# Optimization experiments

Measured on AMD Instinct MI355X. Metric: run time of the kernel, lower is better.

## Reference

```python
import math, functools
import jax, jax.numpy as jnp
from jax import lax

D_MODEL = 1024
BATCH = 4
SEQ = 8192
DEPTH = 2

GRID_W = 64
CTX_LEN = 256
HEAD_DIM = 64
N_FREQ = HEAD_DIM // 4
ROPE_THETA = 10000.0
Q_BLOCK = 128
A_HEADS = 8
A_KV_HEADS = 2
LRU_WIDTH = 512
LRU_BLOCKS = 8
LRU_BW = LRU_WIDTH // LRU_BLOCKS
CONV_WIDTH = 4
LRU_C = 8.0
C_HEADS = 4
C_VDIM = 2 * HEAD_DIM
N_BRANCH = 3
BRANCH_W = 512
N_EXPERTS = 16
EC_FACTOR = 2
D_EXPERT = 2752
DN_ALPHA = (2 * DEPTH) ** 0.25
DN_BETA = (8 * DEPTH) ** -0.25
LN_EPS = 1e-5
RMS_EPS = 1e-6

A_Q = A_HEADS * HEAD_DIM
A_KV = A_KV_HEADS * HEAD_DIM
C_QK = C_HEADS * 2 * HEAD_DIM
C_V = C_HEADS * C_VDIM
SPLITS = (A_Q, A_KV, A_KV, LRU_WIDTH, LRU_WIDTH, C_QK, C_QK, C_V, N_BRANCH * D_MODEL)
SPLIT_IDX = tuple(sum(SPLITS[:i + 1]) for i in range(len(SPLITS) - 1))
D_IN = sum(SPLITS)


def layer_norm(x, g, b):
    xf = x.astype(jnp.float32)
    mu = jnp.mean(xf, -1, keepdims=True)
    var = jnp.mean(jnp.square(xf - mu), -1, keepdims=True)
    return ((xf - mu) * lax.rsqrt(var + LN_EPS)).astype(x.dtype) * g + b


def rms_norm(x, g):
    xf = x.astype(jnp.float32)
    return (xf * lax.rsqrt(jnp.mean(jnp.square(xf), -1, keepdims=True) + RMS_EPS)).astype(x.dtype) * g


def rope_tables(seq, dtype):
    rows = seq // GRID_W
    row = jnp.repeat(jnp.arange(rows, dtype=jnp.int32), GRID_W)
    col = jnp.tile(jnp.arange(GRID_W, dtype=jnp.int32), rows)
    inv = ROPE_THETA ** (-jnp.arange(N_FREQ, dtype=jnp.float32) / N_FREQ)
    ang = jnp.stack([row, col], -1).astype(jnp.float32)[..., None] * inv
    return jnp.cos(ang).astype(dtype), jnp.sin(ang).astype(dtype)


def apply_rope(x, cos, sin):
    b, s, h, _ = x.shape
    xr = x.reshape(b, s, h, 2, 2, N_FREQ)
    x1, x2 = xr[..., 0, :], xr[..., 1, :]
    cs, sn = cos[None, :, None], sin[None, :, None]
    out = jnp.stack([x1 * cs - x2 * sn, x2 * cs + x1 * sn], axis=-2)
    return out.reshape(x.shape)


def gqa_chunk(q, k, v):
    s = jnp.einsum("bqkgd,bnkd->bkgqn", q, k).astype(jnp.float32)
    p = jax.nn.softmax(s, axis=-1).astype(v.dtype)
    return jnp.einsum("bkgqn,bnkd->bqkgd", p, v)


def diff_chunk(q, k, v, lam):
    s = jnp.einsum("bqhjd,bnhjd->bhjqn", q, k).astype(jnp.float32)
    p = jax.nn.softmax(s, axis=-1)
    a = (p[:, :, 0] - lam * p[:, :, 1]).astype(v.dtype)
    return jnp.einsum("bhqn,bnhe->bqhe", a, v)


def blockwise(chunk_fn, q, *kv):
    b, s = q.shape[:2]
    qb = jnp.moveaxis(q.reshape((b, s // Q_BLOCK, Q_BLOCK) + q.shape[2:]), 1, 0)
    o = lax.map(lambda qi: chunk_fn(qi, *kv), qb)
    o = jnp.moveaxis(o, 0, 1)
    return o.reshape((b, s) + o.shape[3:])


def depthwise_conv(x, w, bias):
    left = CONV_WIDTH // 2
    y = lax.conv_general_dilated(
        x, w[:, None, :], window_strides=(1,), padding=[(left, CONV_WIDTH - 1 - left)],
        dimension_numbers=("NWC", "WIO", "NWC"), feature_group_count=x.shape[-1])
    return y + bias


def lru_gates(u, w_a, b_a, w_x, b_x, lam):
    ub = u.reshape(u.shape[:-1] + (LRU_BLOCKS, LRU_BW))
    r = jax.nn.sigmoid(jnp.einsum("btgi,gij->btgj", ub, w_a).reshape(u.shape) + b_a)
    i = jax.nn.sigmoid(jnp.einsum("btgi,gij->btgj", ub, w_x).reshape(u.shape) + b_x)
    log_a = -LRU_C * r.astype(jnp.float32) * jax.nn.softplus(-lam.astype(jnp.float32))
    a = jnp.exp(log_a)
    bterm = jnp.sqrt(-jnp.expm1(2.0 * log_a)) * (i * u).astype(jnp.float32)
    return a, bterm


def linear_scan(a, b, h0, reverse):
    if reverse:
        a, b = jnp.flip(a, 1), jnp.flip(b, 1)
    comb = lambda l, r: (l[0] * r[0], r[0] * l[1] + r[1])
    acum, hz = lax.associative_scan(comb, (a, b), axis=1)
    h = hz + acum * h0[:, None, :]
    return jnp.flip(h, 1) if reverse else h


def rglru(x, xc, conv_w, conv_b, w_a, b_a, w_x, b_x, lam, need_ctx):
    u = depthwise_conv(x, conv_w, conv_b)
    uc = depthwise_conv(xc, conv_w, conv_b)
    h0 = jnp.zeros((x.shape[0], x.shape[-1]), jnp.float32)
    hs_l, hs_c = [], []
    for d, rev in ((0, False), (1, True)):
        a_c, b_c = lru_gates(uc, w_a[d], b_a[d], w_x[d], b_x[d], lam[d])
        h_c = linear_scan(a_c, b_c, h0, rev)
        a_l, b_l = lru_gates(u, w_a[d], b_a[d], w_x[d], b_x[d], lam[d])
        hs_l.append(linear_scan(a_l, b_l, h_c[:, 0] if rev else h_c[:, -1], rev))
        hs_c.append(h_c)
    y = (hs_l[0] + hs_l[1]).astype(x.dtype)
    yc = (hs_c[0] + hs_c[1]).astype(x.dtype) if need_ctx else None
    return y, yc


def diff_post(y, g, lam_init):
    y = rms_norm(y, g) * (1.0 - lam_init)
    return y.reshape(y.shape[:2] + (-1,))


def merge_branches(ya, yb, yc, gm, w_branch, w_out):
    br = jnp.stack([ya, yb, yc], axis=-2)
    p = jnp.einsum("btni,nid->btnd", br, w_branch)
    gates = jax.nn.sigmoid(gm.reshape(gm.shape[:-1] + (N_BRANCH, D_MODEL)))
    return jnp.sum(gates * p, axis=-2) @ w_out


def token_mixer(h, hc, cos, sin, w_in, a_q_norm, a_k_norm, conv_w, conv_b, lw_a, lb_a, lw_x, lb_x,
                llam, diff_lambda, diff_subln, w_branch, w_out, lam_init, need_ctx):
    b, s, _ = h.shape
    lc = hc.shape[1]
    grp = A_HEADS // A_KV_HEADS
    scale = HEAD_DIM ** -0.5
    qa, ka, va, xb, gb, qc, kc, vc, gm = jnp.split(h @ w_in, SPLIT_IDX, axis=-1)
    qa_c, ka_c, va_c, xb_c, gb_c, qc_c, kc_c, vc_c, gm_c = jnp.split(hc @ w_in, SPLIT_IDX, axis=-1)

    qa = apply_rope(rms_norm(qa.reshape(b, s, A_HEADS, HEAD_DIM), a_q_norm), cos, sin) * scale
    ka = apply_rope(rms_norm(ka.reshape(b, s, A_KV_HEADS, HEAD_DIM), a_k_norm), cos, sin)
    ka_c = rms_norm(ka_c.reshape(b, lc, A_KV_HEADS, HEAD_DIM), a_k_norm)
    va_c = va_c.reshape(b, lc, A_KV_HEADS, HEAD_DIM)
    ka_all = jnp.concatenate([ka_c, ka], axis=1)
    va_all = jnp.concatenate([va_c, va.reshape(b, s, A_KV_HEADS, HEAD_DIM)], axis=1)
    ya = blockwise(gqa_chunk, qa.reshape(b, s, A_KV_HEADS, grp, HEAD_DIM), ka_all, va_all)
    ya = ya.reshape(b, s, A_Q)

    hb, hb_c = rglru(xb, xb_c, conv_w, conv_b, lw_a, lb_a, lw_x, lb_x, llam, need_ctx)
    yb = hb * jax.nn.gelu(gb)

    lq1, lk1, lq2, lk2 = diff_lambda.astype(jnp.float32)
    lam = jnp.exp(jnp.sum(lq1 * lk1)) - jnp.exp(jnp.sum(lq2 * lk2)) + lam_init
    qc = apply_rope(qc.reshape(b, s, 2 * C_HEADS, HEAD_DIM), cos, sin).reshape(b, s, C_HEADS, 2, HEAD_DIM) * scale
    kc = apply_rope(kc.reshape(b, s, 2 * C_HEADS, HEAD_DIM), cos, sin).reshape(b, s, C_HEADS, 2, HEAD_DIM)
    kc_c = kc_c.reshape(b, lc, C_HEADS, 2, HEAD_DIM)
    vc_c = vc_c.reshape(b, lc, C_HEADS, C_VDIM)
    kc_all = jnp.concatenate([kc_c, kc], axis=1)
    vc_all = jnp.concatenate([vc_c, vc.reshape(b, s, C_HEADS, C_VDIM)], axis=1)
    yc = diff_post(blockwise(functools.partial(diff_chunk, lam=lam), qc, kc_all, vc_all), diff_subln, lam_init)

    o = merge_branches(ya, yb, yc, gm, w_branch, w_out)
    if not need_ctx:
        return o, None

    qa_c = rms_norm(qa_c.reshape(b, lc, A_HEADS, HEAD_DIM), a_q_norm) * scale
    ya_c = gqa_chunk(qa_c.reshape(b, lc, A_KV_HEADS, grp, HEAD_DIM), ka_c, va_c).reshape(b, lc, A_Q)
    yb_c = hb_c * jax.nn.gelu(gb_c)
    qc_c = qc_c.reshape(b, lc, C_HEADS, 2, HEAD_DIM) * scale
    yc_c = diff_post(diff_chunk(qc_c, kc_c, vc_c, lam), diff_subln, lam_init)
    oc = merge_branches(ya_c, yb_c, yc_c, gm_c, w_branch, w_out)
    return o, oc


def expert_choice(h, w_router, w_gate, w_up, w_down):
    b, n, d = h.shape
    cap = EC_FACTOR * n // N_EXPERTS
    aff = jax.nn.softmax((h @ w_router).astype(jnp.float32), axis=-1)
    vals, idx = lax.top_k(jnp.swapaxes(aff, 1, 2), cap)
    flat_idx = idx.reshape(b, -1)
    xg = jax.vmap(lambda hb, ib: hb[ib])(h, flat_idx).reshape(b, N_EXPERTS, cap, d)
    act = jax.nn.silu(jnp.einsum("becd,edf->becf", xg, w_gate)) * jnp.einsum("becd,edf->becf", xg, w_up)
    out = jnp.einsum("becf,efd->becd", act, w_down) * vals[..., None].astype(h.dtype)
    return jax.vmap(lambda ob, ib: jnp.zeros((n, d), h.dtype).at[ib].add(ob))(out.reshape(b, -1, d), flat_idx)


def setup_inputs(seed: int = 0) -> dict:
    key = jax.random.key(seed)
    ks = jax.random.split(key, 32)
    L, D, E, F = DEPTH, D_MODEL, N_EXPERTS, D_EXPERT
    nrm = lambda k, shape, sd: jax.random.normal(k, shape, jnp.float32) * sd
    u = jax.random.uniform(ks[13], (L, 2, LRU_WIDTH), jnp.float32, 0.9, 0.999)
    a = u ** (1.0 / LRU_C)
    return {
        "x": nrm(ks[0], (BATCH, SEQ, D), 1.0),
        "c": nrm(ks[1], (BATCH, D), 1.0),
        "ctx": nrm(ks[2], (BATCH, CTX_LEN, D), 1.0),
        "c_ctx": nrm(ks[3], (D,), 1.0),
        "w_ada": nrm(ks[4], (L, D, 6 * D), 0.5 * D ** -0.5),
        "b_ada": nrm(ks[5], (L, 6 * D), 0.02),
        "w_in": nrm(ks[6], (L, D, D_IN), D ** -0.5),
        "a_q_norm": 1.0 + nrm(ks[7], (L, HEAD_DIM), 0.02),
        "a_k_norm": 1.0 + nrm(ks[8], (L, HEAD_DIM), 0.02),
        "lru_conv_w": nrm(ks[9], (L, CONV_WIDTH, LRU_WIDTH), CONV_WIDTH ** -0.5),
        "lru_conv_b": nrm(ks[10], (L, LRU_WIDTH), 0.02),
        "lru_w_a": nrm(ks[11], (L, 2, LRU_BLOCKS, LRU_BW, LRU_BW), LRU_BW ** -0.5),
        "lru_b_a": nrm(ks[12], (L, 2, LRU_WIDTH), 0.02),
        "lru_w_x": nrm(ks[14], (L, 2, LRU_BLOCKS, LRU_BW, LRU_BW), LRU_BW ** -0.5),
        "lru_b_x": nrm(ks[15], (L, 2, LRU_WIDTH), 0.02),
        "lru_lambda": jnp.log(a) - jnp.log1p(-a),
        "diff_lambda": nrm(ks[16], (L, 4, HEAD_DIM), 0.1),
        "diff_subln": 1.0 + nrm(ks[17], (L, C_VDIM), 0.02),
        "w_branch": nrm(ks[18], (L, N_BRANCH, BRANCH_W, D), BRANCH_W ** -0.5 * DN_BETA),
        "w_out": nrm(ks[19], (L, D, D), D ** -0.5 * DN_BETA),
        "ln1_g": 1.0 + nrm(ks[20], (L, D), 0.02),
        "ln1_b": nrm(ks[21], (L, D), 0.02),
        "w_router": nrm(ks[22], (L, D, E), D ** -0.5),
        "w_gate": nrm(ks[23], (L, E, D, F), D ** -0.5),
        "w_up": nrm(ks[24], (L, E, D, F), D ** -0.5),
        "w_down": nrm(ks[25], (L, E, F, D), F ** -0.5 * DN_BETA),
        "ln2_g": 1.0 + nrm(ks[26], (L, D), 0.02),
# ... rest of the reference not shown
```

## Files before the change

### kernel.hip

```cpp
#include <hip/hip_runtime.h>
#include <hip/hip_bf16.h>
#include <cstdio>
#include <cstdint>
#include <cmath>

#ifndef MK_PER_PHASE
#define MK_PER_PHASE 0
#endif

constexpr int D = 1024, NB = 4, SEQ = 8192, CTX = 256, DEPTH = 2;
constexpr int T = NB * SEQ;
constexpr int TC = NB * CTX;
constexpr int R = T + TC;
constexpr int KVL = CTX + SEQ;
constexpr int DIN = 6400;
constexpr int NE = 16, FF = 2752, FFP = 2816, CAP = 1024, CAPC = 32;
constexpr int EROWS = 4352;
constexpr int MROWS = NE * EROWS;
constexpr float LN_EPS = 1e-5f, RMS_EPS = 1e-6f;
constexpr float DN_ALPHA = 1.41421356237309515f;
constexpr float WSC_GU = 32.0f, WSC_D = 128.0f;
constexpr float C2 = 0.125f * 1.4426950408889634f;

constexpr size_t al256(size_t x) { return (x + 255) & ~(size_t)255; }
// ... 585 lines not shown
  float*wsf=(float*)(shm+LDS_WS)+wid*64;
  const bf16*ksrc=Kh+(long)lane*kp+wid*8;
  const bf16*vsrc=Vh+(long)(16*(wid&3)+(lane>>2))*vp+(wid>>2)*32+(lane&3)*8;
  const unsigned kdst=lds0+LDS_K+wid*1024, vdst=lds0+LDS_V+wid*1024;
  #define DMA_K(t,slot) glds16(ksrc+(long)(t)*KVBLK*kp,(unsigned)__builtin_amdgcn_readfirstlane(kdst+(slot)))
  #define DMA_V(t,slot) glds16(vsrc+(long)(t)*KVBLK*vp,(unsigned)__builtin_amdgcn_readfirstlane(vdst+(slot)))
  const int vb0=(int)(lds0+LDS_V)+((lane>>4)&1)*32+(lane&3)*8+(4*hi+((lane&15)>>2))*64;
  const char*Kbase=shm+LDS_K; bf16x8 kf[8];
  const lds_cptr shm3=(lds_cptr)shm; const lds_cptr kp0=shm3+LDS_K+hi*1024+r32*16; const lds_cptr vp0=shm3+LDS_V+((lane>>4)&1)*32+(lane&3)*8+(4*hi+((lane&15)>>2))*64;
  DMA_K(0,0);DMA_V(0,0);DMA_K(1,SLOTB);
  bf16x8 qr[4];
  #pragma unroll
  for(int d0=0;d0<4;++d0)qr[d0]=*reinterpret_cast<const bf16x8*>(&Qw[(long)r32*qp+d0*16+hi*8]);
  float mhat=0.f,l_reg=0.f;f32x16 o[2];o[0]=f32x16{};o[1]=f32x16{};f32x16 negm=f32x16{};asm volatile("":"+v"(negm));
  #define CMASK(P0,P1,t) do{}while(0)
  bool resc=false;
  #define START(P0,P1) do{ resc=false; if constexpr(!NOMAX){ const float rm=rowmax(P0,P1); \
    { const float dl=rm; mhat=fadd_s(mhat,dl); \
      _Pragma("unroll") for(int r=0;r<16;++r){P0[r]=fsub_s(P0[r],dl);P1[r]=fsub_s(P1[r],dl);} \
      _Pragma("unroll") for(int r=0;r<16;++r)negm[r]=-mhat; asm volatile("":"+v"(negm)); } } \
    _Pragma("unroll") for(int r=0;r<16;++r)P0[r]=__builtin_amdgcn_exp2f(P0[r]); }while(0)
  #define RESC() do{ if(resc){ asm volatile("s_waitcnt lgkmcnt(0)":::"memory"); \
      _Pragma("unroll") for(int d_=0;d_<2;++d_) _Pragma("unroll") for(int r=0;r<16;++r)o[d_][r]*=wsf[crow(r,hi)]; } }while(0)
  f32x16 pA0,pA1,pB0,pB1;
  int sl_prev=0,sl_cur=0,sl_next=SLOTB;
  #define ROT() do{sl_prev=sl_cur;sl_cur=sl_next;sl_next=(sl_next==(NSLOT-1)*SLOTB)?0:sl_next+SLOTB;}while(0)
  DMA_K(2,2*SLOTB);
  WAIT_BAR(3);
  qkt(pA0,pA1,Kbase,qr,negm,r32,hi);asm volatile("s_nop 15\n\ts_nop 7":"+v"(pA0),"+v"(pA1));CMASK(pA0,pA1,0);
  START(pA0,pA1);
  _Pragma("unroll") for(int r=0;r<16;++r)pA1[r]=__builtin_amdgcn_exp2f(pA1[r]);
  WAIT_BAR(0);
  DMA_K(3,0);DMA_V(1,SLOTB);
  ROT();
  kload8(kf,kp0+sl_cur);
  WAIT_BAR(2);
  s16x4 vlo[8],vhi[8]; u32x4 pw0,pw1,pw2,pw3;
  #define PKW(P,B) cvtpk_s(P[B],P[B+1])
  #define PAF(k) __builtin_bit_cast(bf16x8,pw##k)
  #define VFR(i) (bf16x8){vlo[i][0],vlo[i][1],vlo[i][2],vlo[i][3],vhi[i][0],vhi[i][1],vhi[i][2],vhi[i][3]}
  #define PIN(x) asm volatile("":"+v"(x))
  #define MX3(a,b,c) __builtin_fmaxf(__builtin_fmaxf((a),(b)),(c))
  #define GAPA(MF,A0,A1,A2,A3,W0,W1,PW) do{ MF; sacc+=A0; sacc+=A1; sacc+=A2; sacc+=A3; PIN(sacc); W0; W1; PIN(PW); SBAR(); }while(0)
  #define EX(v) __builtin_amdgcn_exp2f(v)
  #define GAPB(MF,X,B) do{ MF; X[B]=EX(X[B]); X[B+1]=EX(X[B+1]); X[B+2]=EX(X[B+2]); X[B+3]=EX(X[B+3]); PIN(X); SBAR(); }while(0)
  #define VRD(i) do{ vlo[i]=vtr(vp_+(((i)>>2)*4096+((i)&3)*1024)); vhi[i]=vtr(vp_+(((i)>>2)*4096+((i)&3)*1024+512)); }while(0)
  #define KRD(G,j) do{ if(G){ kload2(kf,kp0+sl_next,j); SBAR(); } }while(0)
  #define STEP(C0,C1,P0,P1,t,GK,GV,GL) do{ SBAR(); \
    const lds_cptr vp_=vp0+sl_prev; \
    VRD(0); SBAR(); float sacc=(P0[0]+P0[1]); \
    GAPA(C0=__builtin_amdgcn_mfma_f32_32x32x16_bf16(kf[0],qr[0],negm,0,0,0), P0[2],P0[3],P0[4],P0[5],     pw0[0]=PKW(P0,0), pw0[1]=PKW(P0,2), pw0); \
    VRD(4); SBAR(); GAPA(C1=__builtin_amdgcn_mfma_f32_32x32x16_bf16(kf[1],qr[0],negm,0,0,0), P0[6],P0[7],P0[8],P0[9],     pw0[2]=PKW(P0,4), pw0[3]=PKW(P0,6), pw0); \
    VRD(1); SBAR(); GAPA(C0=__builtin_amdgcn_mfma_f32_32x32x16_bf16(kf[2],qr[1],C0,0,0,0),   P0[10],P0[11],P0[12],P0[13], pw1[0]=PKW(P0,8), pw1[1]=PKW(P0,10), pw1); \
    VRD(5); SBAR(); GAPA(C1=__builtin_amdgcn_mfma_f32_32x32x16_bf16(kf[3],qr[1],C1,0,0,0),   P0[14],P0[15],P1[0],P1[1],   pw1[2]=PKW(P0,12),pw1[3]=PKW(P0,14), pw1); \
    VRD(2); SBAR(); GAPA(C0=__builtin_amdgcn_mfma_f32_32x32x16_bf16(kf[4],qr[2],C0,0,0,0),   P1[2],P1[3],P1[4],P1[5],     pw2[0]=PKW(P1,0), pw2[1]=PKW(P1,2), pw2); \
    VRD(6); SBAR(); GAPA(C1=__builtin_amdgcn_mfma_f32_32x32x16_bf16(kf[5],qr[2],C1,0,0,0),   P1[6],P1[7],P1[8],P1[9],     pw2[2]=PKW(P1,4), pw2[3]=PKW(P1,6), pw2); \
    VRD(3); SBAR(); GAPA(C0=__builtin_amdgcn_mfma_f32_32x32x16_bf16(kf[6],qr[3],C0,0,0,0),   P1[10],P1[11],P1[12],P1[13], pw3[0]=PKW(P1,8), pw3[1]=PKW(P1,10), pw3); \
    VRD(7); SBAR(); GAPA(C1=__builtin_amdgcn_mfma_f32_32x32x16_bf16(kf[7],qr[3],C1,0,0,0),   P1[14],P1[15],0.f,0.f,       pw3[2]=PKW(P1,12),pw3[3]=PKW(P1,14), pw3); \
    l_reg+=sacc; \
    if(GK){DMA_K((t)+3,sl_cur);} if(GV){DMA_V((t)+1,sl_next);} \
    CMASK(C0,C1,t); \
    if constexpr(!NOMAX){ float a=MX3(C0[0],C0[1],C1[0]),b=MX3(C0[2],C0[3],C1[1]); a=MX3(a,C1[2],C1[3]); \
      _Pragma("unroll") for(int r=4;r<16;r+=4){a=MX3(a,C0[r],C0[r+1]);b=MX3(b,C0[r+2],C0[r+3]);a=MX3(a,C1[r],C1[r+1]);b=MX3(b,C1[r+2],C1[r+3]);} \
      float rm=__builtin_fmaxf(a,b); { auto rr=__builtin_amdgcn_permlane32_swap(__float_as_uint(rm),__float_as_uint(rm),false,false); rm=__builtin_fmaxf(__uint_as_float(rr[0]),__uint_as_float(rr[1])); } \
      resc=false; \
      if(__builtin_expect(__any(rm>(float)THRL),0)){ const float dl=__builtin_fmaxf(rm,0.f); mhat+=dl; \
        _Pragma("unroll") for(int r=0;r<16;++r){C0[r]-=dl;C1[r]-=dl;} \
        _Pragma("unroll") for(int r=0;r<16;++r)negm[r]=-mhat; asm volatile("":"+v"(negm)); \
        const float f=__builtin_amdgcn_exp2f(-dl); l_reg*=f; if(hi==0)wsf[r32]=f; resc=true; } } \
    SBAR(); \
    GAPB(o[0]=__builtin_amdgcn_mfma_f32_32x32x16_bf16(PAF(0),VFR(0),o[0],0,0,0), C0,0); \
    GAPB(o[1]=__builtin_amdgcn_mfma_f32_32x32x16_bf16(PAF(0),VFR(4),o[1],0,0,0), C0,4); \
    KRD(GL,0); GAPB(o[0]=__builtin_amdgcn_mfma_f32_32x32x16_bf16(PAF(1),VFR(1),o[0],0,0,0), C0,8); \
    KRD(GL,1); GAPB(o[1]=__builtin_amdgcn_mfma_f32_32x32x16_bf16(PAF(1),VFR(5),o[1],0,0,0), C0,12); \
    KRD(GL,2); GAPB(o[0]=__builtin_amdgcn_mfma_f32_32x32x16_bf16(PAF(2),VFR(2),o[0],0,0,0), C1,0); \
    KRD(GL,3); GAPB(o[1]=__builtin_amdgcn_mfma_f32_32x32x16_bf16(PAF(2),VFR(6),o[1],0,0,0), C1,4); \
    GAPB(o[0]=__builtin_amdgcn_mfma_f32_32x32x16_bf16(PAF(3),VFR(3),o[0],0,0,0), C1,8); \
    GAPB(o[1]=__builtin_amdgcn_mfma_f32_32x32x16_bf16(PAF(3),VFR(7),o[1],0,0,0), C1,12); \
    }while(0)
  int t=1;
  #undef CMASK
  #define CMASK(P0,P1,t) do{}while(0)
  for(;t+5<NT;t+=2){
    STEP(pB0,pB1,pA0,pA1,t,true,true,true);     WAIT_BAR(2); RESC(); ROT();
    STEP(pA0,pA1,pB0,pB1,t+1,true,true,true);   WAIT_BAR(2); RESC(); ROT();
  }
  #undef CMASK
  #define CMASK(P0,P1,t) do{}while(0)
  #define ENDW(tt) do{ if((tt)+3<NT){WAIT_BAR(2);} else if((tt)+2<NT){WAIT_BAR(1);} else {WAIT_BAR(0);} }while(0)
  for(;t+1<NT;t+=2){
    STEP(pB0,pB1,pA0,pA1,t,(t+3<NT),(t+1<NT),(t+1<NT));       ENDW(t);   RESC(); ROT();
    STEP(pA0,pA1,pB0,pB1,t+1,(t+4<NT),(t+2<NT),(t+2<NT));     ENDW(t+1); RESC(); ROT();
  }
  STEP(pB0,pB1,pA0,pA1,NT-1,false,false,false); RESC();
  { float sacc=pB0[0]+pB0[1]; _Pragma("unroll") for(int r=2;r<16;++r)sacc+=pB0[r]; _Pragma("unroll") for(int r=0;r<16;++r)sacc+=pB1[r]; l_reg+=sacc;
    pw0=(u32x4){PKW(pB0,0),PKW(pB0,2),PKW(pB0,4),PKW(pB0,6)};pw1=(u32x4){PKW(pB0,8),PKW(pB0,10),PKW(pB0,12),PKW(pB0,14)};pw2=(u32x4){PKW(pB1,0),PKW(pB1,2),PKW(pB1,4),PKW(pB1,6)};pw3=(u32x4){PKW(pB1,8),PKW(pB1,10),PKW(pB1,12),PKW(pB1,14)};
    SBAR(); pv(o,vb0+sl_cur,PAF(0),PAF(1),PAF(2),PAF(3)); }
  #undef PKW
  #undef PAF
  #undef VFR
  #undef PIN
  #undef MX3
  #undef GAPA
  #undef GAPB
  #undef EX
  #undef VRD
  #undef KRD
  #undef STEP
  #undef ENDW
  {auto rr=__builtin_amdgcn_permlane32_swap(__float_as_uint(l_reg),__float_as_uint(l_reg),false,false);l_reg=__uint_as_float(rr[0])+__uint_as_float(rr[1]);}
  if(hi==0)wsf[32+r32]=l_reg;asm volatile("s_waitcnt lgkmcnt(0)":::"memory");
  float rli[16];
  #pragma unroll
  for(int r=0;r<16;++r)rli[r]=__builtin_amdgcn_rcpf(wsf[32+crow(r,hi)]);
  bf16*Ow=Ou+(long)(wid*QBLK)*op;
  { bf16*stg=(bf16*)(shm+LDS_OST)+wid*2048;
    #pragma unroll
    for(int r=0;r<16;++r){const int orow=crow(r,hi);
      #pragma unroll
      for(int d0=0;d0<2;++d0)stg[orow*64+d0*32+r32]=__float2bfloat16(o[d0][r]*rli[r]);}
    asm volatile("s_waitcnt lgkmcnt(0)":::"memory");
    #pragma unroll
    for(int i=0;i<4;++i){const int row=i*8+(lane>>3),ch=lane&7; const u32x4 v=*(const u32x4*)(stg+row*64+ch*8); ATTN_STORE16(Ow+(long)row*op+ch*8,v);} }
  asm volatile("s_waitcnt lgkmcnt(0)\n\ts_barrier":::"memory");
  #undef DMA_K
  #undef DMA_V
  #undef CMASK
  #undef START
  #undef RESC
  #undef ROT
}

constexpr int U2_K=0, U2_V=4*SLOTB, U2_WS=8*SLOTB, U2_OST=U2_WS+NW*64*4;
__device__ __forceinline__ void attn_unit2(const bf16*Qu,int qp,const bf16*__restrict__ Kh,int kp,const bf16*__restrict__ Vh,int vp,bf16*Ou,int op,int NT,char*shm,int tid_in){
  int tid_=tid_in; asm volatile("":"+v"(tid_));
  const int tid=tid_,lane=tid&63,r32=lane&31,hi=lane>>5; const int wid=__builtin_amdgcn_readfirstlane(tid>>6);
  const bf16*Qw=Qu+(long)(wid*64)*qp;
  const unsigned lds0=(unsigned)(uintptr_t)shm;
  float*wsf=(float*)(shm+U2_WS)+wid*64;
  const bf16*ksrc=Kh+(long)lane*kp+wid*8;
  const bf16*vsrc=Vh+(long)(16*(wid&3)+(lane>>2))*vp+(wid>>2)*32+(lane&3)*8;
  const unsigned kdst=lds0+U2_K+wid*1024, vdst=lds0+U2_V+wid*1024;
  #define DMA_K(t,slot) glds16(ksrc+(long)(t)*KVBLK*kp,(unsigned)__builtin_amdgcn_readfirstlane(kdst+(slot)))
  #define DMA_V(t,slot) glds16(vsrc+(long)(t)*KVBLK*vp,(unsigned)__builtin_amdgcn_readfirstlane(vdst+(slot)))
  const lds_cptr shm3=(lds_cptr)shm; const lds_cptr kp0=shm3+U2_K+hi*1024+r32*16; const lds_cptr vp0=shm3+U2_V+((lane>>4)&1)*32+(lane&3)*8+(4*hi+((lane&15)>>2))*64;
  DMA_K(0,0);DMA_V(0,0);DMA_K(1,SLOTB);DMA_V(1,SLOTB);DMA_K(2,2*SLOTB);DMA_V(2,2*SLOTB);
  bf16x8 qa[4],qb[4];
  #pragma unroll
  for(int d0=0;d0<4;++d0){qa[d0]=*reinterpret_cast<const bf16x8*>(&Qw[(long)r32*qp+d0*16+hi*8]);qb[d0]=*reinterpret_cast<const bf16x8*>(&Qw[(long)(32+r32)*qp+d0*16+hi*8]);}
  float la=0.f,lb=0.f; f32x16 oa[2],ob[2]; oa[0]=f32x16{};oa[1]=f32x16{};ob[0]=f32x16{};ob[1]=f32x16{};
  asm volatile("s_waitcnt vmcnt(0) lgkmcnt(0)\n\ts_barrier":::"memory");
  int sl_cur=0,sl_n1=SLOTB,sl_n3=3*SLOTB;
  bf16x8 kf[8]; kload8(kf,kp0);
  for(int t=0;t<NT;++t){
    if(t>0){ if(t+2<NT) asm volatile("s_waitcnt vmcnt(2) lgkmcnt(0)\n\ts_barrier":::"memory"); else asm volatile("s_waitcnt vmcnt(0) lgkmcnt(0)\n\ts_barrier":::"memory"); }
    if(t+3<NT){DMA_K(t+3,sl_n3);DMA_V(t+3,sl_n3);}
    f32x16 a0,a1,b0,b1; const f32x16 z16=f32x16{};
    #pragma unroll
    for(int d0=0;d0<4;++d0){ a0=__builtin_amdgcn_mfma_f32_32x32x16_bf16(kf[2*d0],qa[d0],d0==0?z16:a0,0,0,0); a1=__builtin_amdgcn_mfma_f32_32x32x16_bf16(kf[2*d0+1],qa[d0],d0==0?z16:a1,0,0,0); }
    SBAR();
    const lds_cptr vq=vp0+sl_cur; s16x4 vlo[8],vhi[8];
    #pragma unroll
    for(int i=0;i<8;++i){ vlo[i]=vtr(vq+((i>>2)*4096+(i&3)*1024)); vhi[i]=vtr(vq+((i>>2)*4096+(i&3)*1024+512)); }
    SBAR();
    #define X4(P,B) do{ P[B]=__builtin_amdgcn_exp2f(P[B]); P[B+1]=__builtin_amdgcn_exp2f(P[B+1]); P[B+2]=__builtin_amdgcn_exp2f(P[B+2]); P[B+3]=__builtin_amdgcn_exp2f(P[B+3]); asm volatile("":"+v"(P)); SBAR(); }while(0)
    b0=__builtin_amdgcn_mfma_f32_32x32x16_bf16(kf[0],qb[0],z16,0,0,0); X4(a0,0);
    b1=__builtin_amdgcn_mfma_f32_32x32x16_bf16(kf[1],qb[0],z16,0,0,0); X4(a0,4);
    b0=__builtin_amdgcn_mfma_f32_32x32x16_bf16(kf[2],qb[1],b0,0,0,0);  X4(a0,8);
    b1=__builtin_amdgcn_mfma_f32_32x32x16_bf16(kf[3],qb[1],b1,0,0,0);  X4(a0,12);
    b0=__builtin_amdgcn_mfma_f32_32x32x16_bf16(kf[4],qb[2],b0,0,0,0);  X4(a1,0);
    b1=__builtin_amdgcn_mfma_f32_32x32x16_bf16(kf[5],qb[2],b1,0,0,0);  X4(a1,4);
    b0=__builtin_amdgcn_mfma_f32_32x32x16_bf16(kf[6],qb[3],b0,0,0,0);  X4(a1,8);
    b1=__builtin_amdgcn_mfma_f32_32x32x16_bf16(kf[7],qb[3],b1,0,0,0);  X4(a1,12);
    #define VF(i) (bf16x8){vlo[i][0],vlo[i][1],vlo[i][2],vlo[i][3],vhi[i][0],vhi[i][1],vhi[i][2],vhi[i][3]}
    float sa=0.f,sb=0.f;
    #pragma unroll
    for(int r=0;r<16;++r) sa+=a0[r]+a1[r];
    u32x4 pa[4],pb[4];
    pa[0]=(u32x4){cvtpk_s(a0[0],a0[1]),cvtpk_s(a0[2],a0[3]),cvtpk_s(a0[4],a0[5]),cvtpk_s(a0[6],a0[7])}; pa[1]=(u32x4){cvtpk_s(a0[8],a0[9]),cvtpk_s(a0[10],a0[11]),cvtpk_s(a0[12],a0[13]),cvtpk_s(a0[14],a0[15])};
    pa[2]=(u32x4){cvtpk_s(a1[0],a1[1]),cvtpk_s(a1[2],a1[3]),cvtpk_s(a1[4],a1[5]),cvtpk_s(a1[6],a1[7])}; pa[3]=(u32x4){cvtpk_s(a1[8],a1[9]),cvtpk_s(a1[10],a1[11]),cvtpk_s(a1[12],a1[13]),cvtpk_s(a1[14],a1[15])};
    SBAR();
    #define PVA(ks,d0) oa[d0]=__builtin_amdgcn_mfma_f32_32x32x16_bf16(__builtin_bit_cast(bf16x8,pa[ks]),VF((ks)+4*(d0)),oa[d0],0,0,0)
    #define PVB(ks,d0) ob[d0]=__builtin_amdgcn_mfma_f32_32x32x16_bf16(__builtin_bit_cast(bf16x8,pb[ks]),VF((ks)+4*(d0)),ob[d0],0,0,0)
    PVA(0,0); X4(b0,0); PVA(0,1); X4(b0,4); PVA(1,0); X4(b0,8); PVA(1,1); X4(b0,12);
    PVA(2,0); X4(b1,0); PVA(2,1); X4(b1,4); PVA(3,0); X4(b1,8); PVA(3,1); X4(b1,12);
    #pragma unroll
    for(int r=0;r<16;++r) sb+=b0[r]+b1[r];
    pb[0]=(u32x4){cvtpk_s(b0[0],b0[1]),cvtpk_s(b0[2],b0[3]),cvtpk_s(b0[4],b0[5]),cvtpk_s(b0[6],b0[7])}; pb[1]=(u32x4){cvtpk_s(b0[8],b0[9]),cvtpk_s(b0[10],b0[11]),cvtpk_s(b0[12],b0[13]),cvtpk_s(b0[14],b0[15])};
    pb[2]=(u32x4){cvtpk_s(b1[0],b1[1]),cvtpk_s(b1[2],b1[3]),cvtpk_s(b1[4],b1[5]),cvtpk_s(b1[6],b1[7])}; pb[3]=(u32x4){cvtpk_s(b1[8],b1[9]),cvtpk_s(b1[10],b1[11]),cvtpk_s(b1[12],b1[13]),cvtpk_s(b1[14],b1[15])};
    la+=sa; lb+=sb;
    SBAR();
    if(t+1<NT) kload8(kf,kp0+sl_n1);
    PVB(0,0); PVB(0,1); PVB(1,0); PVB(1,1); PVB(2,0); PVB(2,1); PVB(3,0); PVB(3,1);
    SBAR();
    #undef X4
    #undef VF
    #undef PVA
    #undef PVB
    sl_cur=(sl_cur==3*SLOTB)?0:sl_cur+SLOTB; sl_n1=(sl_n1==3*SLOTB)?0:sl_n1+SLOTB; sl_n3=(sl_n3==3*SLOTB)?0:sl_n3+SLOTB;
  }
  bf16*stg=(bf16*)(shm+U2_OST)+wid*2048;
  #pragma unroll
  for(int blk=0;blk<2;++blk){ float l_reg=blk?lb:la; const f32x16 o0=blk?ob[0]:oa[0], o1=blk?ob[1]:oa[1];
    {auto rr=__builtin_amdgcn_permlane32_swap(__float_as_uint(l_reg),__float_as_uint(l_reg),false,false);l_reg=__uint_as_float(rr[0])+__uint_as_float(rr[1]);}
    if(hi==0)wsf[32+r32]=l_reg;asm volatile("s_waitcnt lgkmcnt(0)":::"memory");
    float rli[16];
    #pragma unroll
    for(int r=0;r<16;++r)rli[r]=__builtin_amdgcn_rcpf(wsf[32+crow(r,hi)]);
    #pragma unroll
    for(int r=0;r<16;++r){const int orow=crow(r,hi); stg[orow*64+r32]=__float2bfloat16(o0[r]*rli[r]); stg[orow*64+32+r32]=__float2bfloat16(o1[r]*rli[r]);}
    asm volatile("s_waitcnt lgkmcnt(0)":::"memory");
    bf16*Ow=Ou+(long)(wid*64+blk*32)*op;
    #pragma unroll
    for(int i=0;i<4;++i){const int row=i*8+(lane>>3),ch=lane&7; const u32x4 v=*(const u32x4*)(stg+row*64+ch*8); ATTN_STORE16(Ow+(long)row*op+ch*8,v);}
    asm volatile("s_waitcnt lgkmcnt(0)":::"memory"); }
  asm volatile("s_waitcnt lgkmcnt(0)\n\ts_barrier":::"memory");
  #undef DMA_K
  #undef DMA_V
}
constexpr int V2_LDS_K=0, V2_LDS_V=3*8192, V2_LDS_WS=V2_LDS_V+3*16384, V2_LDS_OST=V2_LDS_WS+NW*64*4, V2_LDS_BYTES=V2_LDS_OST+NW*4096;
__device__ __forceinline__ void qkt0(f32x16&p0,f32x16&p1,const char*Kslot,const bf16x8*qr,int r32,int hi){
  const char*kb=Kslot+hi*1024+r32*16; const f32x16 z=f32x16{};
  #pragma unroll
  for(int d0=0;d0<4;++d0){
    const bf16x8 b0=*reinterpret_cast<const bf16x8*>(kb+d0*2048);
    const bf16x8 b1=*reinterpret_cast<const bf16x8*>(kb+d0*2048+512);
    if(d0==0){p0=__builtin_amdgcn_mfma_f32_32x32x16_bf16(b0,qr[0],z,0,0,0);p1=__builtin_amdgcn_mfma_f32_32x32x16_bf16(b1,qr[0],z,0,0,0);}
    else{p0=__builtin_amdgcn_mfma_f32_32x32x16_bf16(b0,qr[d0],p0,0,0,0);p1=__builtin_amdgcn_mfma_f32_32x32x16_bf16(b1,qr[d0],p1,0,0,0);}}
}
__device__ __forceinline__ void pv4(f32x16*o,int vb,bf16x8 pa0,bf16x8 pa1,bf16x8 pa2,bf16x8 pa3){
  #pragma unroll
  for(int d0=0;d0<4;++d0){s16x4 lo[4],hi[4];
    #pragma unroll
    for(int ks=0;ks<4;++ks){
      asm volatile("ds_read_b64_tr_b16 %0,%1 offset:%c2":"=&v"(lo[ks]):"v"(vb),"i"(d0*4096+ks*1024):"memory");
      asm volatile("ds_read_b64_tr_b16 %0,%1 offset:%c2":"=&v"(hi[ks]):"v"(vb),"i"(d0*4096+ks*1024+512):"memory");}
    asm volatile("s_waitcnt lgkmcnt(0)":::"memory");SBAR();
    #define PK(k) (bf16x8){lo[k][0],lo[k][1],lo[k][2],lo[k][3],hi[k][0],hi[k][1],hi[k][2],hi[k][3]}
    o[d0]=__builtin_amdgcn_mfma_f32_32x32x16_bf16(pa0,PK(0),o[d0],0,0,0);
    o[d0]=__builtin_amdgcn_mfma_f32_32x32x16_bf16(pa1,PK(1),o[d0],0,0,0);
    o[d0]=__builtin_amdgcn_mfma_f32_32x32x16_bf16(pa2,PK(2),o[d0],0,0,0);
    o[d0]=__builtin_amdgcn_mfma_f32_32x32x16_bf16(pa3,PK(3),o[d0],0,0,0);
    #undef PK
  }
}
template<int THRL,bool NOMAX=false> __device__ __forceinline__ void attn_unit_v128(const bf16*Qu,int qp,const bf16*__restrict__ Kh,int kp,const bf16*__restrict__ Vh,int vp,bf16*Ou,int op,int NT,char*shm,int tid_in){
  int tid_=tid_in; asm volatile("":"+v"(tid_));
  const int tid=tid_,lane=tid&63,r32=lane&31,hi=lane>>5; const int wid=__builtin_amdgcn_readfirstlane(tid>>6);
  const bf16*Qw=Qu+(long)(wid*QBLK)*qp;
  const unsigned lds0=(unsigned)(uintptr_t)shm;
  float*wsf=(float*)(shm+V2_LDS_WS)+wid*64;
  const bf16*ksrc=Kh+(long)lane*kp+wid*8;
  const bf16*vsrc=Vh+(long)(16*(wid&3)+(lane>>2))*vp+(wid>>2)*32+(lane&3)*8;
  const unsigned kdst=lds0+V2_LDS_K+wid*1024, vdst=lds0+V2_LDS_V+wid*1024;
  #define DMA_K(t,slot) glds16(ksrc+(long)(t)*KVBLK*kp,(unsigned)__builtin_amdgcn_readfirstlane(kdst+(slot)))
  #define DMA_V(t,slot) do{ glds16(vsrc+(long)(t)*KVBLK*vp,(unsigned)__builtin_amdgcn_readfirstlane(vdst+2*(slot))); glds16(vsrc+64+(long)(t)*KVBLK*vp,(unsigned)__builtin_amdgcn_readfirstlane(vdst+2*(slot)+8192)); }while(0)
  const int vb0=(int)(lds0+V2_LDS_V)+((lane>>4)&1)*32+(lane&3)*8+(4*hi+((lane&15)>>2))*64;
  const char*Kbase=shm+V2_LDS_K; bf16x8 kf[8];
  const lds_cptr shm3=(lds_cptr)shm; const lds_cptr kp0=shm3+V2_LDS_K+hi*1024+r32*16; const lds_cptr vp0=shm3+V2_LDS_V+((lane>>4)&1)*32+(lane&3)*8+(4*hi+((lane&15)>>2))*64;
  DMA_K(0,0);DMA_V(0,0);DMA_K(1,SLOTB);
  bf16x8 qr[4];
  #pragma unroll
  for(int d0=0;d0<4;++d0)qr[d0]=*reinterpret_cast<const bf16x8*>(&Qw[(long)r32*qp+d0*16+hi*8]);
  float mhat=0.f,l_reg=0.f;f32x16 o[4];o[0]=f32x16{};o[1]=f32x16{};o[2]=f32x16{};o[3]=f32x16{};
  const f32x16 zero16=f32x16{};
  bool resc=false;
  #define START(P0,P1) do{ resc=false; if constexpr(NOMAX){ _Pragma("unroll") for(int r=0;r<16;++r){P0[r]=__builtin_amdgcn_exp2f(P0[r]);} } \
    else { const float rm=rowmax(P0,P1); mhat=rm; _Pragma("unroll") for(int r=0;r<16;++r){P0[r]=__builtin_amdgcn_exp2f(fsub_s(P0[r],mhat));} } }while(0)
  #define RESC() do{ if(resc){ asm volatile("s_waitcnt lgkmcnt(0)":::"memory"); \
      _Pragma("unroll") for(int d_=0;d_<4;++d_) _Pragma("unroll") for(int r=0;r<16;++r)o[d_][r]*=wsf[crow(r,hi)]; } }while(0)
  f32x16 pA0,pA1,pB0,pB1;
  int sl_prev=0,sl_cur=0,sl_next=SLOTB;
  #define ROT() do{sl_prev=sl_cur;sl_cur=sl_next;sl_next=(sl_next==(NSLOT-1)*SLOTB)?0:sl_next+SLOTB;}while(0)
  DMA_K(2,2*SLOTB);
  WAIT_BAR(3);
  qkt0(pA0,pA1,Kbase,qr,r32,hi);asm volatile("s_nop 15\n\ts_nop 7":"+v"(pA0),"+v"(pA1));
  START(pA0,pA1);
  if constexpr(NOMAX){ _Pragma("unroll") for(int r=0;r<16;++r)pA1[r]=__builtin_amdgcn_exp2f(pA1[r]); } else { _Pragma("unroll") for(int r=0;r<16;++r)pA1[r]=__builtin_amdgcn_exp2f(fsub_s(pA1[r],mhat)); }
  WAIT_BAR(0);
  DMA_K(3,0);DMA_V(1,SLOTB);
  ROT();
  kload8(kf,kp0+sl_cur);
  WAIT_BAR(3);
  s16x4 vwl[5],vwh[5]; u32x4 pw0,pw1,pw2,pw3;
  #define PKW(P,B) cvtpk_s(P[B],P[B+1])
  #define PAF(k) __builtin_bit_cast(bf16x8,pw##k)
  #define VWF(s) (bf16x8){vwl[s][0],vwl[s][1],vwl[s][2],vwl[s][3],vwh[s][0],vwh[s][1],vwh[s][2],vwh[s][3]}
  #define PIN(x) asm volatile("":"+v"(x))
  #define MX3(a,b,c) __builtin_fmaxf(__builtin_fmaxf((a),(b)),(c))
  #define GAPA(MF,A0,A1,A2,A3,W0,W1,PW) do{ MF; sacc+=A0; sacc+=A1; sacc+=A2; sacc+=A3; PIN(sacc); W0; W1; PIN(PW); SBAR(); }while(0)
  #define EXS(v) (NOMAX?__builtin_amdgcn_exp2f(v):__builtin_amdgcn_exp2f((v)-mhat))
  #define GAPB(MF,X,B) do{ MF; X[B]=EXS(X[B]); X[B+1]=EXS(X[B+1]); PIN(X); SBAR(); }while(0)
  #define VRD(f,s) do{ vwl[s]=vtr(vp_+(((f)>>2)*4096+((f)&3)*1024)); vwh[s]=vtr(vp_+(((f)>>2)*4096+((f)&3)*1024+512)); }while(0)
  #define KRD(G,j) do{ if(G){ kload2(kf,kp0+sl_next,j); SBAR(); } }while(0)
  #define PVM(i) o[(i)&3]=__builtin_amdgcn_mfma_f32_32x32x16_bf16(PAF_SEL((i)>>2),VWF((i)%5),o[(i)&3],0,0,0)
  #define PAF_SEL(k) ((k)==0?PAF(0):(k)==1?PAF(1):(k)==2?PAF(2):PAF(3))
  #define VNEXT(i) do{ if((i)+5<16){ VRD((((i)+5)>>2)+4*(((i)+5)&3),(i)%5); SBAR(); } }while(0)
  #define STEP(C0,C1,P0,P1,t,GK,GV,GL) do{ SBAR(); \
    const lds_cptr vp_=vp0+2*sl_prev; \
    float sacc=(P0[0]+P0[1]); \
    GAPA(C0=__builtin_amdgcn_mfma_f32_32x32x16_bf16(kf[0],qr[0],zero16,0,0,0), P0[2],P0[3],P0[4],P0[5],     pw0[0]=PKW(P0,0), pw0[1]=PKW(P0,2), pw0); \
    GAPA(C1=__builtin_amdgcn_mfma_f32_32x32x16_bf16(kf[1],qr[0],zero16,0,0,0), P0[6],P0[7],P0[8],P0[9],     pw0[2]=PKW(P0,4), pw0[3]=PKW(P0,6), pw0); \
    GAPA(C0=__builtin_amdgcn_mfma_f32_32x32x16_bf16(kf[2],qr[1],C0,0,0,0),   P0[10],P0[11],P0[12],P0[13], pw1[0]=PKW(P0,8), pw1[1]=PKW(P0,10), pw1); \
    VRD(0,0); SBAR(); GAPA(C1=__builtin_amdgcn_mfma_f32_32x32x16_bf16(kf[3],qr[1],C1,0,0,0),   P0[14],P0[15],P1[0],P1[1],   pw1[2]=PKW(P0,12),pw1[3]=PKW(P0,14), pw1); \
    VRD(4,1); SBAR(); GAPA(C0=__builtin_amdgcn_mfma_f32_32x32x16_bf16(kf[4],qr[2],C0,0,0,0),   P1[2],P1[3],P1[4],P1[5],     pw2[0]=PKW(P1,0), pw2[1]=PKW(P1,2), pw2); \
    VRD(8,2); SBAR(); GAPA(C1=__builtin_amdgcn_mfma_f32_32x32x16_bf16(kf[5],qr[2],C1,0,0,0),   P1[6],P1[7],P1[8],P1[9],     pw2[2]=PKW(P1,4), pw2[3]=PKW(P1,6), pw2); \
    VRD(12,3); SBAR(); GAPA(C0=__builtin_amdgcn_mfma_f32_32x32x16_bf16(kf[6],qr[3],C0,0,0,0),   P1[10],P1[11],P1[12],P1[13], pw3[0]=PKW(P1,8), pw3[1]=PKW(P1,10), pw3); \
    VRD(1,4); SBAR(); GAPA(C1=__builtin_amdgcn_mfma_f32_32x32x16_bf16(kf[7],qr[3],C1,0,0,0),   P1[14],P1[15],0.f,0.f,       pw3[2]=PKW(P1,12),pw3[3]=PKW(P1,14), pw3); \
    l_reg+=sacc; \
    if(GK){DMA_K((t)+3,sl_cur);} if(GV){DMA_V((t)+1,sl_next);} \
    if constexpr(!NOMAX){ float a=MX3(C0[0],C0[1],C1[0]),b=MX3(C0[2],C0[3],C1[1]); a=MX3(a,C1[2],C1[3]); \
      _Pragma("unroll") for(int r=4;r<16;r+=4){a=MX3(a,C0[r],C0[r+1]);b=MX3(b,C0[r+2],C0[r+3]);a=MX3(a,C1[r],C1[r+1]);b=MX3(b,C1[r+2],C1[r+3]);} \
      float rm=__builtin_fmaxf(a,b); { auto rr=__builtin_amdgcn_permlane32_swap(__float_as_uint(rm),__float_as_uint(rm),false,false); rm=__builtin_fmaxf(__uint_as_float(rr[0]),__uint_as_float(rr[1])); } \
      resc=false; const float rel=rm-mhat; \
      if(__builtin_expect(__any(rel>(float)THRL),0)){ const float dl=__builtin_fmaxf(rel,0.f); mhat+=dl; \
        const float f=__builtin_amdgcn_exp2f(-dl); l_reg*=f; if(hi==0)wsf[r32]=f; resc=true; } } \
    SBAR(); \
    GAPB(PVM(0),C0,0);  VNEXT(0); \
    GAPB(PVM(1),C0,2);  VNEXT(1); \
    GAPB(PVM(2),C0,4);  VNEXT(2); \
    GAPB(PVM(3),C0,6);  VNEXT(3); \
    KRD(GL,0); GAPB(PVM(4),C0,8);  VNEXT(4); \
    GAPB(PVM(5),C0,10); VNEXT(5); \
    GAPB(PVM(6),C0,12); VNEXT(6); \
    KRD(GL,1); GAPB(PVM(7),C0,14); VNEXT(7); \
    GAPB(PVM(8),C1,0);  VNEXT(8); \
    GAPB(PVM(9),C1,2);  VNEXT(9); \
    KRD(GL,2); GAPB(PVM(10),C1,4); VNEXT(10); \
    GAPB(PVM(11),C1,6); \
    GAPB(PVM(12),C1,8); \
    KRD(GL,3); GAPB(PVM(13),C1,10); \
    GAPB(PVM(14),C1,12); \
    GAPB(PVM(15),C1,14); \
    }while(0)
  int t=1;
  for(;t+5<NT;t+=2){
    STEP(pB0,pB1,pA0,pA1,t,true,true,true);     WAIT_BAR(3); RESC(); ROT();
    STEP(pA0,pA1,pB0,pB1,t+1,true,true,true);   WAIT_BAR(3); RESC(); ROT();
  }
  #define ENDW(tt) do{ if((tt)+3<NT){WAIT_BAR(3);} else if((tt)+2<NT){WAIT_BAR(2);} else {WAIT_BAR(0);} }while(0)
  for(;t+1<NT;t+=2){
    STEP(pB0,pB1,pA0,pA1,t,(t+3<NT),(t+1<NT),(t+1<NT));       ENDW(t);   RESC(); ROT();
    STEP(pA0,pA1,pB0,pB1,t+1,(t+4<NT),(t+2<NT),(t+2<NT));     ENDW(t+1); RESC(); ROT();
  }
  STEP(pB0,pB1,pA0,pA1,NT-1,false,false,false); RESC();
  { float sacc=pB0[0]+pB0[1]; _Pragma("unroll") for(int r=2;r<16;++r)sacc+=pB0[r]; _Pragma("unroll") for(int r=0;r<16;++r)sacc+=pB1[r]; l_reg+=sacc;
    pw0=(u32x4){PKW(pB0,0),PKW(pB0,2),PKW(pB0,4),PKW(pB0,6)};pw1=(u32x4){PKW(pB0,8),PKW(pB0,10),PKW(pB0,12),PKW(pB0,14)};pw2=(u32x4){PKW(pB1,0),PKW(pB1,2),PKW(pB1,4),PKW(pB1,6)};pw3=(u32x4){PKW(pB1,8),PKW(pB1,10),PKW(pB1,12),PKW(pB1,14)};
    SBAR(); pv4(o,vb0+2*sl_cur,PAF(0),PAF(1),PAF(2),PAF(3)); }
  #undef PKW
  #undef PAF
  #undef VWF
  #undef PIN
  #undef MX3
// ... 970 lines not shown
```

Before: 6.370 ms.

## Software-pipeline attention inner loop across KV tiles to overlap MFMA with exp

Restructures the flash-attention inner loop so the QK^T MFMAs for the next KV tile (first half of the query rows) run interleaved with the softmax row-sum and packing of the current tile's second half, and the next tile's exp runs alongside the PV MFMAs. The first tile's scores and exponentials are computed before the loop as a prologue. Row sums and bf16 packing are also interleaved in small chunks with MFMA issue. This aims to keep the matrix and vector units busy at the same time, at the cost of more live registers, which could lower occupancy or cause spills. V fragments are loaded twice per iteration (VLD is called again before the PVB block), which adds LDS reads.

```diff
diff --git a/kernel.hip b/kernel.hip
--- a/kernel.hip
+++ b/kernel.hip
@@ -761,53 +761,48 @@
   asm volatile("s_waitcnt vmcnt(0) lgkmcnt(0)\n\ts_barrier":::"memory");
   int sl_cur=0,sl_n1=SLOTB,sl_n3=3*SLOTB;
   bf16x8 kf[8]; kload8(kf,kp0);
+  f32x16 a0,a1,b0,b1; const f32x16 z16=f32x16{}; u32x4 pa[4],pb[4];
+  #define MF(k,q,c) __builtin_amdgcn_mfma_f32_32x32x16_bf16(k,q,c,0,0,0)
+  #define X4(P,B) do{ P[B]=__builtin_amdgcn_exp2f(P[B]); P[B+1]=__builtin_amdgcn_exp2f(P[B+1]); P[B+2]=__builtin_amdgcn_exp2f(P[B+2]); P[B+3]=__builtin_amdgcn_exp2f(P[B+3]); asm volatile("":"+v"(P)); SBAR(); }while(0)
+  #define SP4(SUM,P,B,PW,H) do{ SUM+=P[B]; SUM+=P[B+1]; SUM+=P[B+2]; SUM+=P[B+3]; asm volatile("":"+v"(SUM)); PW[(H)*2]=cvtpk_s(P[B],P[B+1]); PW[(H)*2+1]=cvtpk_s(P[B+2],P[B+3]); asm volatile("":"+v"(PW)); SBAR(); }while(0)
+  #pragma unroll
+  for(int d0=0;d0<4;++d0){ a0=MF(kf[2*d0],qa[d0],d0==0?z16:a0); a1=MF(kf[2*d0+1],qa[d0],d0==0?z16:a1); }
+  #pragma unroll
+  for(int r=0;r<16;++r){a0[r]=__builtin_amdgcn_exp2f(a0[r]);a1[r]=__builtin_amdgcn_exp2f(a1[r]);}
   for(int t=0;t<NT;++t){
     if(t>0){ if(t+2<NT) asm volatile("s_waitcnt vmcnt(2) lgkmcnt(0)\n\ts_barrier":::"memory"); else asm volatile("s_waitcnt vmcnt(0) lgkmcnt(0)\n\ts_barrier":::"memory"); }
     if(t+3<NT){DMA_K(t+3,sl_n3);DMA_V(t+3,sl_n3);}
-    f32x16 a0,a1,b0,b1; const f32x16 z16=f32x16{};
-    #pragma unroll
-    for(int d0=0;d0<4;++d0){ a0=__builtin_amdgcn_mfma_f32_32x32x16_bf16(kf[2*d0],qa[d0],d0==0?z16:a0,0,0,0); a1=__builtin_amdgcn_mfma_f32_32x32x16_bf16(kf[2*d0+1],qa[d0],d0==0?z16:a1,0,0,0); }
-    SBAR();
-    const lds_cptr vq=vp0+sl_cur; s16x4 vlo[8],vhi[8];
-    #pragma unroll
-    for(int i=0;i<8;++i){ vlo[i]=vtr(vq+((i>>2)*4096+(i&3)*1024)); vhi[i]=vtr(vq+((i>>2)*4096+(i&3)*1024+512)); }
-    SBAR();
-    #define X4(P,B) do{ P[B]=__builtin_amdgcn_exp2f(P[B]); P[B+1]=__builtin_amdgcn_exp2f(P[B+1]); P[B+2]=__builtin_amdgcn_exp2f(P[B+2]); P[B+3]=__builtin_amdgcn_exp2f(P[B+3]); asm volatile("":"+v"(P)); SBAR(); }while(0)
-    b0=__builtin_amdgcn_mfma_f32_32x32x16_bf16(kf[0],qb[0],z16,0,0,0); X4(a0,0);
-    b1=__builtin_amdgcn_mfma_f32_32x32x16_bf16(kf[1],qb[0],z16,0,0,0); X4(a0,4);
-    b0=__builtin_amdgcn_mfma_f32_32x32x16_bf16(kf[2],qb[1],b0,0,0,0);  X4(a0,8);
-    b1=__builtin_amdgcn_mfma_f32_32x32x16_bf16(kf[3],qb[1],b1,0,0,0);  X4(a0,12);
-    b0=__builtin_amdgcn_mfma_f32_32x32x16_bf16(kf[4],qb[2],b0,0,0,0);  X4(a1,0);
-    b1=__builtin_amdgcn_mfma_f32_32x32x16_bf16(kf[5],qb[2],b1,0,0,0);  X4(a1,4);
-    b0=__builtin_amdgcn_mfma_f32_32x32x16_bf16(kf[6],qb[3],b0,0,0,0);  X4(a1,8);
-    b1=__builtin_amdgcn_mfma_f32_32x32x16_bf16(kf[7],qb[3],b1,0,0,0);  X4(a1,12);
+    const bool nx=t+1<NT; const lds_cptr vq=vp0+sl_cur; s16x4 vlo[8],vhi[8]; float sa=0.f,sb=0.f;
+    #define VLD() do{ _Pragma("unroll") for(int i=0;i<8;++i){ vlo[i]=vtr(vq+((i>>2)*4096+(i&3)*1024)); vhi[i]=vtr(vq+((i>>2)*4096+(i&3)*1024+512)); } }while(0)
     #define VF(i) (bf16x8){vlo[i][0],vlo[i][1],vlo[i][2],vlo[i][3],vhi[i][0],vhi[i][1],vhi[i][2],vhi[i][3]}
-    float sa=0.f,sb=0.f;
-    #pragma unroll
-    for(int r=0;r<16;++r) sa+=a0[r]+a1[r];
-    u32x4 pa[4],pb[4];
-    pa[0]=(u32x4){cvtpk_s(a0[0],a0[1]),cvtpk_s(a0[2],a0[3]),cvtpk_s(a0[4],a0[5]),cvtpk_s(a0[6],a0[7])}; pa[1]=(u32x4){cvtpk_s(a0[8],a0[9]),cvtpk_s(a0[10],a0[11]),cvtpk_s(a0[12],a0[13]),cvtpk_s(a0[14],a0[15])};
-    pa[2]=(u32x4){cvtpk_s(a1[0],a1[1]),cvtpk_s(a1[2],a1[3]),cvtpk_s(a1[4],a1[5]),cvtpk_s(a1[6],a1[7])}; pa[3]=(u32x4){cvtpk_s(a1[8],a1[9]),cvtpk_s(a1[10],a1[11]),cvtpk_s(a1[12],a1[13]),cvtpk_s(a1[14],a1[15])};
-    SBAR();
-    #define PVA(ks,d0) oa[d0]=__builtin_amdgcn_mfma_f32_32x32x16_bf16(__builtin_bit_cast(bf16x8,pa[ks]),VF((ks)+4*(d0)),oa[d0],0,0,0)
-    #define PVB(ks,d0) ob[d0]=__builtin_amdgcn_mfma_f32_32x32x16_bf16(__builtin_bit_cast(bf16x8,pb[ks]),VF((ks)+4*(d0)),ob[d0],0,0,0)
+    b0=MF(kf[0],qb[0],z16); SP4(sa,a0,0,pa[0],0);  b1=MF(kf[1],qb[0],z16); SP4(sa,a0,4,pa[0],1);
+    b0=MF(kf[2],qb[1],b0);  SP4(sa,a0,8,pa[1],0);  b1=MF(kf[3],qb[1],b1);  SP4(sa,a0,12,pa[1],1);
+    b0=MF(kf[4],qb[2],b0);  SP4(sa,a1,0,pa[2],0);  b1=MF(kf[5],qb[2],b1);  SP4(sa,a1,4,pa[2],1);
+    b0=MF(kf[6],qb[3],b0);  SP4(sa,a1,8,pa[3],0);  b1=MF(kf[7],qb[3],b1);  SP4(sa,a1,12,pa[3],1);
+    la+=sa;
+    VLD(); if(nx) kload8(kf,kp0+sl_n1);
+    #define PVA(ks,d0) oa[d0]=MF(__builtin_bit_cast(bf16x8,pa[ks]),VF((ks)+4*(d0)),oa[d0])
+    #define PVB(ks,d0) ob[d0]=MF(__builtin_bit_cast(bf16x8,pb[ks]),VF((ks)+4*(d0)),ob[d0])
     PVA(0,0); X4(b0,0); PVA(0,1); X4(b0,4); PVA(1,0); X4(b0,8); PVA(1,1); X4(b0,12);
     PVA(2,0); X4(b1,0); PVA(2,1); X4(b1,4); PVA(3,0); X4(b1,8); PVA(3,1); X4(b1,12);
-    #pragma unroll
-    for(int r=0;r<16;++r) sb+=b0[r]+b1[r];
-    pb[0]=(u32x4){cvtpk_s(b0[0],b0[1]),cvtpk_s(b0[2],b0[3]),cvtpk_s(b0[4],b0[5]),cvtpk_s(b0[6],b0[7])}; pb[1]=(u32x4){cvtpk_s(b0[8],b0[9]),cvtpk_s(b0[10],b0[11]),cvtpk_s(b0[12],b0[13]),cvtpk_s(b0[14],b0[15])};
-    pb[2]=(u32x4){cvtpk_s(b1[0],b1[1]),cvtpk_s(b1[2],b1[3]),cvtpk_s(b1[4],b1[5]),cvtpk_s(b1[6],b1[7])}; pb[3]=(u32x4){cvtpk_s(b1[8],b1[9]),cvtpk_s(b1[10],b1[11]),cvtpk_s(b1[12],b1[13]),cvtpk_s(b1[14],b1[15])};
-    la+=sa; lb+=sb;
+    if(nx){ a0=MF(kf[0],qa[0],z16); } SP4(sb,b0,0,pb[0],0);  if(nx){ a1=MF(kf[1],qa[0],z16); } SP4(sb,b0,4,pb[0],1);
+    if(nx){ a0=MF(kf[2],qa[1],a0); }  SP4(sb,b0,8,pb[1],0);  if(nx){ a1=MF(kf[3],qa[1],a1); }  SP4(sb,b0,12,pb[1],1);
+    if(nx){ a0=MF(kf[4],qa[2],a0); }  SP4(sb,b1,0,pb[2],0);  if(nx){ a1=MF(kf[5],qa[2],a1); }  SP4(sb,b1,4,pb[2],1);
+    if(nx){ a0=MF(kf[6],qa[3],a0); }  SP4(sb,b1,8,pb[3],0);  if(nx){ a1=MF(kf[7],qa[3],a1); }  SP4(sb,b1,12,pb[3],1);
+    lb+=sb;
+    VLD(); SBAR();
+    PVB(0,0); if(nx) X4(a0,0); PVB(0,1); if(nx) X4(a0,4); PVB(1,0); if(nx) X4(a0,8); PVB(1,1); if(nx) X4(a0,12);
+    PVB(2,0); if(nx) X4(a1,0); PVB(2,1); if(nx) X4(a1,4); PVB(3,0); if(nx) X4(a1,8); PVB(3,1); if(nx) X4(a1,12);
     SBAR();
-    if(t+1<NT) kload8(kf,kp0+sl_n1);
-    PVB(0,0); PVB(0,1); PVB(1,0); PVB(1,1); PVB(2,0); PVB(2,1); PVB(3,0); PVB(3,1);
-    SBAR();
-    #undef X4
+    #undef VLD
     #undef VF
     #undef PVA
     #undef PVB
     sl_cur=(sl_cur==3*SLOTB)?0:sl_cur+SLOTB; sl_n1=(sl_n1==3*SLOTB)?0:sl_n1+SLOTB; sl_n3=(sl_n3==3*SLOTB)?0:sl_n3+SLOTB;
   }
+  #undef MF
+  #undef X4
+  #undef SP4
   bf16*stg=(bf16*)(shm+U2_OST)+wid*2048;
   #pragma unroll
   for(int blk=0;blk<2;++blk){ float l_reg=blk?lb:la; const f32x16 o0=blk?ob[0]:oa[0], o1=blk?ob[1]:oa[1];
```

Measured after the change: 6.369 ms. Within noise of the previous version (-0.0%).
